# Performance work log

Measured on AMD Instinct MI355X. Metric: run time of the kernel, lower is better.

## Reference

```python
import math
import jax
import jax.numpy as jnp
from jax import lax

D_MODEL = 2048
BATCH = 4
SEQ = 4096
DEPTH = 2

GRID_W = 64
CTX_LEN = 256
BRANCH_W = D_MODEL // 2
N_BRANCH = 3
MLA_NOPE = 128
MLA_ROPE = 64
MLA_V = 128
MLA_HEADS = BRANCH_W // MLA_V
MLA_Q_LORA = 512
MLA_KV_LORA = 512
ROPE_THETA = 10000.0
Q_BLOCK = 128
RWKV_HEAD = 64
RWKV_HEADS = BRANCH_W // RWKV_HEAD
RWKV_W = BRANCH_W
RWKV_DECAY_LORA = 64
RWKV_A_LORA = 64
RWKV_GATE_LORA = 160
RWKV_CONV = 3
RWKV_GN_EPS = 64e-5
L2_EPS = 1e-12
S5_WIDTH = BRANCH_W
S5_GROUP = 16
S5_GROUPS = S5_WIDTH // S5_GROUP
S5_STATE = 64
S5_DT_MIN = 1e-3
S5_DT_MAX = 1e-1
D_FF = 4 * D_MODEL
NORM_EPS = 1e-6
IN_SPLITS = (MLA_Q_LORA, MLA_KV_LORA, MLA_ROPE,
             RWKV_W, RWKV_W, RWKV_W,
             RWKV_DECAY_LORA, RWKV_DECAY_LORA, RWKV_A_LORA, RWKV_A_LORA, RWKV_GATE_LORA,
             S5_WIDTH, N_BRANCH * D_MODEL)
N_IN = sum(IN_SPLITS)


def rms_norm(x, g, eps=NORM_EPS):
    xf = x.astype(jnp.float32)
    y = xf * lax.rsqrt(jnp.mean(xf * xf, axis=-1, keepdims=True) + eps)
    return (y * g.astype(jnp.float32)).astype(x.dtype)


def modulate(h, shift, scale):
    return h * (1.0 + scale) + shift


def split_cols(z):
    out, start = [], 0
    for n in IN_SPLITS:
        out.append(z[..., start:start + n])
        start += n
    return out


def axial_rope_tables(rows, dtype):
    row = jnp.repeat(jnp.arange(rows, dtype=jnp.float32), GRID_W)
    col = jnp.tile(jnp.arange(GRID_W, dtype=jnp.float32), rows)
    n_freq = MLA_ROPE // 4
    inv = ROPE_THETA ** (-jnp.arange(n_freq, dtype=jnp.float32) / n_freq)
    ang = jnp.concatenate([row[:, None] * inv, col[:, None] * inv], axis=-1)
    return jnp.cos(ang).astype(dtype), jnp.sin(ang).astype(dtype)


def apply_rope(x, cos, sin):
    cos = cos[None, :, None, :]
    sin = sin[None, :, None, :]
    x1, x2 = jnp.split(x, 2, axis=-1)
    return jnp.concatenate([x1 * cos - x2 * sin, x1 * sin + x2 * cos], axis=-1)


def mla_queries(cq, q_lora_g, w_uq, qn_nope_g, qn_rope_g, rope):
    b, t, _ = cq.shape
    q = (rms_norm(cq, q_lora_g) @ w_uq).reshape(b, t, MLA_HEADS, MLA_NOPE + MLA_ROPE)
    q_nope = rms_norm(q[..., :MLA_NOPE], qn_nope_g)
    q_rope = rms_norm(q[..., MLA_NOPE:], qn_rope_g)
    if rope is not None:
        q_rope = apply_rope(q_rope, rope[0], rope[1])
    return jnp.concatenate([q_nope, q_rope], axis=-1)


def mla_keys_values(ckv, kr, kv_lora_g, w_ukv, kn_nope_g, kn_rope_g, rope):
    b, t, _ = ckv.shape
    kv = (rms_norm(ckv, kv_lora_g) @ w_ukv).reshape(b, t, MLA_HEADS, MLA_NOPE + MLA_V)
    k_nope = rms_norm(kv[..., :MLA_NOPE], kn_nope_g)
    k_rope = rms_norm(kr, kn_rope_g)[:, :, None, :]
    if rope is not None:
        k_rope = apply_rope(k_rope, rope[0], rope[1])
    k = jnp.concatenate([k_nope, jnp.broadcast_to(k_rope, (b, t, MLA_HEADS, MLA_ROPE))], axis=-1)
    return k, kv[..., MLA_NOPE:]


def softmax_attend(q, k, v):
    s = jnp.einsum('bqhd,bkhd->bhqk', q, k).astype(jnp.float32) * (1.0 / math.sqrt(q.shape[-1]))
    p = jax.nn.softmax(s, axis=-1).astype(v.dtype)
    return jnp.einsum('bhqk,bkhd->bqhd', p, v)


def blocked_attend(q, k, v):
    b, t, h, d = q.shape
    nb = t // Q_BLOCK
    qb = q.reshape(b, nb, Q_BLOCK, h, d).transpose(1, 0, 2, 3, 4)
    o = lax.map(lambda qi: softmax_attend(qi, k, v), qb)
    return o.transpose(1, 0, 2, 3, 4).reshape(b, t, h * v.shape[-1])


def centred_dwconv(x, w):
    return lax.conv_general_dilated(x, w[:, None, :].astype(x.dtype), window_strides=(1,), padding='SAME',
                                    dimension_numbers=('NWC', 'WIO', 'NWC'), feature_group_count=x.shape[-1])


def rwkv7_scan(r, decay, k, v, kk, a, s0, reverse, readout):
    f32 = jnp.float32
    xs = [jnp.swapaxes(z, 0, 1).astype(f32) for z in (r, decay, k, v, kk, a)]

    def step(S, inp):
        r_t, w_t, k_t, v_t, kk_t, a_t = inp
        sa = jnp.einsum('bhij,bhj->bhi', S, -kk_t)
        S = (S * w_t[:, :, None, :] + sa[..., None] * (kk_t * a_t)[:, :, None, :]
             + v_t[..., None] * k_t[:, :, None, :])
        y = jnp.einsum('bhij,bhj->bhi', S, r_t) if readout else None
        return S, y

    s, ys = lax.scan(step, s0, xs, reverse=reverse)
    return (jnp.swapaxes(ys, 0, 1) if readout else None), s


def rwkv_branch(r, k, v, wd, ad, gd, conv_w, w0, w2, a0, a2, g2, k_k, k_a, r_k, ln_g, ln_b, s0, readout):
    b, t, _ = r.shape
    heads = lambda z: z.reshape(b, t, RWKV_HEADS, RWKV_HEAD)
    r, k, v = jnp.split(centred_dwconv(jnp.concatenate([r, k, v], axis=-1), conv_w), 3, axis=-1)
    kk = heads(k * k_k).astype(jnp.float32)
    kk = kk * lax.rsqrt(jnp.sum(kk * kk, axis=-1, keepdims=True) + L2_EPS)
    ys, states, k_reps = [], [], []
    for d in range(2):
        w_log = -jax.nn.softplus(-(w0[d] + jnp.tanh(wd[d]) @ w2[d])) - 0.5
        decay = jnp.exp(-jnp.exp(w_log))
        a = jax.nn.sigmoid(a0[d] + ad[d] @ a2[d])
        k_rep = heads(k * (1.0 + (a - 1.0) * k_a))
        y, s = rwkv7_scan(heads(r), heads(decay), k_rep, heads(v), kk, heads(a), s0[d], d == 1, readout)
        ys.append(y)
        states.append(s)
        k_reps.append(k_rep)
    if not readout:
        return None, states
    y = ys[0] + ys[1]
    mu = jnp.mean(y, axis=-1, keepdims=True)
    var = jnp.mean(jnp.square(y - mu), axis=-1, keepdims=True)
    yn = ((y - mu) * lax.rsqrt(var + RWKV_GN_EPS)).reshape(b, t, RWKV_W) * ln_g + ln_b
    k_bonus = 0.5 * (k_reps[0] + k_reps[1])
    bonus = (jnp.sum(heads(r) * k_bonus * r_k, axis=-1, keepdims=True) * heads(v)).reshape(b, t, RWKV_W)
    out = (yn + bonus) * (jax.nn.sigmoid(gd) @ g2)
    return out.astype(r.dtype), states


def s5_discretise(lam_re, lam_im, log_dt, b_re, b_im):
    f32 = jnp.float32
    lam_re, lam_im, b_re, b_im = (z.astype(f32) for z in (lam_re, lam_im, b_re, b_im))
    dt = jnp.exp(log_dt.astype(f32))[:, None]
    mag = jnp.exp(lam_re * dt)
    a_re = mag * jnp.cos(lam_im * dt)
    a_im = mag * jnp.sin(lam_im * dt)
    den = lam_re * lam_re + lam_im * lam_im
    q_re = ((a_re - 1.0) * lam_re + a_im * lam_im) / den
    q_im = (a_im * lam_re - (a_re - 1.0) * lam_im) / den
    bb_re = q_re[..., None] * b_re - q_im[..., None] * b_im
    bb_im = q_re[..., None] * b_im + q_im[..., None] * b_re
    return a_re, a_im, bb_re, bb_im


def complex_linear_combine(e1, e2):
    a1r, a1i, b1r, b1i = e1
    a2r, a2i, b2r, b2i = e2
    return (a2r * a1r - a2i * a1i, a2r * a1i + a2i * a1r,
            a2r * b1r - a2i * b1i + b2r, a2r * b1i + a2i * b1r + b2i)


def s5_states(u, a_re, a_im, bb_re, bb_im, h0, reverse):
    bu_re = jnp.einsum('gpi,tbgi->tbgp', bb_re, u)
    bu_im = jnp.einsum('gpi,tbgi->tbgp', bb_im, u)
    if h0 is not None:
        h0_re, h0_im = h0
        first = -1 if reverse else 0
        bu_re = bu_re.at[first].add(a_re * h0_re - a_im * h0_im)
        bu_im = bu_im.at[first].add(a_re * h0_im + a_im * h0_re)
    t = u.shape[0]
    a_re_t = jnp.broadcast_to(a_re, (t, 1) + a_re.shape)
    a_im_t = jnp.broadcast_to(a_im, (t, 1) + a_im.shape)
    _, _, h_re, h_im = lax.associative_scan(complex_linear_combine, (a_re_t, a_im_t, bu_re, bu_im),
                                            reverse=reverse, axis=0)
    return h_re, h_im


def s5_branch(u, lam_re, lam_im, log_dt, b_re, b_im, c_re, c_im, d_skip, glu_w, glu_b, h0, readout):
    b, t, _ = u.shape
    f32 = jnp.float32
    ut = jnp.swapaxes(u, 0, 1).astype(f32).reshape(t, b, S5_GROUPS, S5_GROUP)
    ys, finals = [], []
    for d in range(2):
        rev = d == 1
        a_re, a_im, bb_re, bb_im = s5_discretise(lam_re[d], lam_im[d], log_dt[d], b_re[d], b_im[d])
        h_re, h_im = s5_states(ut, a_re, a_im, bb_re, bb_im, None if h0 is None else h0[d], rev)
        fin = 0 if rev else -1
        finals.append((h_re[fin], h_im[fin]))
        if readout:
            ys.append(jnp.einsum('gip,tbgp->tbgi', c_re[d].astype(f32), h_re)
                      - jnp.einsum('gip,tbgp->tbgi', c_im[d].astype(f32), h_im))
    if not readout:
        return None, finals
    y = jnp.swapaxes(ys[0] + ys[1], 0, 1).reshape(b, t, S5_WIDTH) + d_skip * u.astype(f32)
    z = jax.nn.gelu(y)
    out = z * jax.nn.sigmoid(z @ glu_w.astype(f32) + glu_b)
    return out.astype(u.dtype), finals


def gated_merge(gate_logits, branches, w_branch, w_out):
    b, t, _ = gate_logits.shape
    gates = jax.nn.sigmoid(gate_logits).reshape(b, t, N_BRANCH, D_MODEL)
    proj = jnp.einsum('btnc,ncd->btnd', jnp.stack(branches, axis=2), w_branch)
    return jnp.einsum('btnd,btnd->btd', gates, proj) @ w_out


def sq_relu_mlp(h, w1, w2):
    return jnp.square(jax.nn.relu(h @ w1)) @ w2


def setup_inputs(seed: int = 0) -> dict:
    key = jax.random.key(seed)
    ks = iter(jax.random.split(key, 48))
    f32 = jnp.float32
    L, D = DEPTH, D_MODEL

    def nrm(shape, scale):
        return scale * jax.random.normal(next(ks), shape, f32)

    def gain(shape):
        return 1.0 + nrm(shape, 0.02)

    n_frac = jnp.arange(RWKV_W, dtype=f32) / (RWKV_W - 1)
# ... rest of the reference not shown
```

## Files before the change

### kernel.hip

```cpp
#include <hip/hip_runtime.h>
#include <hip/hip_cooperative_groups.h>
#include <stdint.h>
#include <cstdio>
namespace cg = cooperative_groups;

#ifndef MULTI_LAUNCH
#define MULTI_LAUNCH 0
#endif

typedef unsigned short bf16;
using bf16x8 = __attribute__((ext_vector_type(8))) short;
using f32x4 = __attribute__((ext_vector_type(4))) float;
using f32x16 = __attribute__((ext_vector_type(16))) float;

#define DEV __device__ __forceinline__
constexpr int NT = 512, NW = 8;

constexpr int DM = 2048, ML = 16384, MC = 1024, MT = 17408, NIN = 11744, DFF = 8192, NKEY = 4352;
constexpr int C_CQ = 0, C_CKV = 512, C_KR = 1024, C_R = 1088, C_WD = 4160, C_AD = 4288, C_GD = 4416, C_U = 4576, C_GATE = 5600;

constexpr size_t OW_IN = 0;
constexpr size_t OW_UQ = OW_IN + (size_t)NIN * 2048;
constexpr size_t OW_UKV = OW_UQ + 1536 * 512;
constexpr size_t OW_W2 = OW_UKV + 2048 * 512;
// ... 122 lines not shown
    __syncthreads();
    {
      int c = tidv;
      int nn = c >> 3, kc = c & 7;
      if (n0 + nn < N && k0 + kc * 8 < dK) {
        uint4 o;
        o.x = pack2(t[(kc * 8 + 0) * 65 + nn], t[(kc * 8 + 1) * 65 + nn]);
        o.y = pack2(t[(kc * 8 + 2) * 65 + nn], t[(kc * 8 + 3) * 65 + nn]);
        o.z = pack2(t[(kc * 8 + 4) * 65 + nn], t[(kc * 8 + 5) * 65 + nn]);
        o.w = pack2(t[(kc * 8 + 6) * 65 + nn], t[(kc * 8 + 7) * 65 + nn]);
        *(uint4*)(dst + (size_t)(n0 + nn) * dK + k0 + kc * 8) = o;
      }
    }
  }
}

DEV void phase_convw(int tidv, int bidv, const Params& p, int l, char* smem) {
  bf16* wb = (bf16*)(p.ws + B_WB);
  convT(tidv, bidv, p.in[8] + (size_t)l * 2048 * NIN, wb + OW_IN, 2048, NIN, nullptr, smem);
  convT(tidv, bidv, p.in[40] + (size_t)l * 2048 * 8192, wb + OW_M1, 2048, 8192, nullptr, smem);
  convT(tidv, bidv, p.in[41] + (size_t)l * 8192 * 2048, wb + OW_M2, 8192, 2048, nullptr, smem);
  for (int n = 0; n < 3; n++)
    convT(tidv, bidv, p.in[38] + (size_t)(l * 3 + n) * 1024 * 2048, wb + OW_BR + (size_t)n * 2048 * 1024, 1024, 2048, nullptr, smem);
  convT(tidv, bidv, p.in[39] + (size_t)l * 2048 * 2048, wb + OW_OUT, 2048, 2048, nullptr, smem);
  convT(tidv, bidv, p.in[11] + (size_t)l * 512 * 1536, wb + OW_UQ, 512, 1536, p.in[9] + l * 512, smem);
  convT(tidv, bidv, p.in[12] + (size_t)l * 512 * 2048, wb + OW_UKV, 512, 2048, p.in[10] + l * 512, smem);
  convT(tidv, bidv, p.in[36] + (size_t)l * 1024 * 1024, wb + OW_GLU, 1024, 1024, nullptr, smem);
  for (int d = 0; d < 2; d++) {
    convT(tidv, bidv, p.in[19] + (size_t)(l * 2 + d) * 64 * 1024, wb + OW_W2 + (size_t)d * 65536, 64, 1024, nullptr, smem);
    convT(tidv, bidv, p.in[21] + (size_t)(l * 2 + d) * 64 * 1024, wb + OW_A2 + (size_t)d * 65536, 64, 1024, nullptr, smem);
  }
  convT(tidv, bidv, p.in[22] + (size_t)l * 160 * 1024, wb + OW_G2, 160, 1024, nullptr, smem, 192);
}

DEV void phase_norm(int tidv, int bidv, const float* xlat, const float* xctx, const float* g, const float* mod, int shOff, int scOff, bf16* H, int nrows) {
  int wave = tidv >> 6, lane = tidv & 63;
  for (int row = bidv * NW + wave; row < nrows; row += gridDim.x * NW) {
    const float* x = row < ML ? xlat + (size_t)row * 2048 : xctx + (size_t)(row - ML) * 2048;
    int b = row < ML ? (row >> 12) : 4;
    const float* sh = mod + b * 12288 + shOff;
    const float* sc = mod + b * 12288 + scOff;
    float4 v[8];
    float ss = 0.f;
#pragma unroll
    for (int i = 0; i < 8; i++) {
      v[i] = *(const float4*)(x + i * 256 + lane * 4);
      ss += v[i].x * v[i].x + v[i].y * v[i].y + v[i].z * v[i].z + v[i].w * v[i].w;
    }
    ss = wsum(ss);
    float rinv = rsqrtf(ss * (1.f / 2048.f) + 1e-6f);
#pragma unroll
    for (int i = 0; i < 8; i++) {
      int c = i * 256 + lane * 4;
      float4 g4 = *(const float4*)(g + c), s4 = *(const float4*)(sc + c), h4 = *(const float4*)(sh + c);
      float y0 = v[i].x * rinv * g4.x * (1.f + s4.x) + h4.x;
      float y1 = v[i].y * rinv * g4.y * (1.f + s4.y) + h4.y;
      float y2 = v[i].z * rinv * g4.z * (1.f + s4.z) + h4.z;
      float y3 = v[i].w * rinv * g4.w * (1.f + s4.w) + h4.w;
      uint2 o;
      o.x = pack2(y0, y1);
      o.y = pack2(y2, y3);
      *(uint2*)(H + (size_t)row * 2048 + c) = o;
    }
  }
}

constexpr int LDT = 72;
constexpr int GA_BYTES = 256 * LDT * 2;
constexpr int GSTAGE = 512 * LDT * 2;
constexpr int SM_RINV = 2 * GSTAGE;
constexpr int SM_ITEM = SM_RINV + 1024;
constexpr int LDS_BYTES = SM_ITEM + 16;
DEV float sumsq8(uint4 r) {
  float s = 0.f, x;
  x = bf2f((bf16)(r.x & 0xffff)); s += x * x; x = bf2f((bf16)(r.x >> 16)); s += x * x;
  x = bf2f((bf16)(r.y & 0xffff)); s += x * x; x = bf2f((bf16)(r.y >> 16)); s += x * x;
  x = bf2f((bf16)(r.z & 0xffff)); s += x * x; x = bf2f((bf16)(r.z >> 16)); s += x * x;
  x = bf2f((bf16)(r.w & 0xffff)); s += x * x; x = bf2f((bf16)(r.w >> 16)); s += x * x;
  return s;
}

template <bool ROWNORM>
DEV void gemm_mainloop(int tidv, int bidv, const bf16* __restrict__ A, int lda, bool amap, const bf16* __restrict__ Bt, int K, int N, int m0, int n0,
                       char* smem, f32x4 (&acc)[8][4]) {
  float* srinv = (float*)(smem + SM_RINV);
  const int tid = tidv, lane = tid & 63, wave = tid >> 6;
  const int wm = wave >> 2, wn = wave & 3;
  const int lr = tid >> 3, kc = tid & 7;
  const char* abase = (const char*)(A + (size_t)m0 * lda);
  const char* bbase = (const char*)(Bt + (size_t)n0 * K);
  const uint32_t voa = (uint32_t)(lr * lda + kc * 8) * 2u;
  const uint32_t astep = (uint32_t)(64 * lda) * 2u;
  int nr0 = n0 + lr; if (nr0 > N - 1) nr0 = N - 1;
  int nr1 = n0 + lr + 64; if (nr1 > N - 1) nr1 = N - 1;
  int nr2 = n0 + lr + 128; if (nr2 > N - 1) nr2 = N - 1;
  int nr3 = n0 + lr + 192; if (nr3 > N - 1) nr3 = N - 1;
  const uint32_t vob0 = (uint32_t)((nr0 - n0) * K + kc * 8) * 2u;
  const uint32_t vob1 = (uint32_t)((nr1 - n0) * K + kc * 8) * 2u;
  const uint32_t vob2 = (uint32_t)((nr2 - n0) * K + kc * 8) * 2u;
  const uint32_t vob3 = (uint32_t)((nr3 - n0) * K + kc * 8) * 2u;
  const uint32_t lds_st = (uint32_t)(lr * LDT + kc * 8) * 2u;
  const int nk = K >> 6;
  uint4 xa0, xa1, xa2, xa3, xb0, xb1, xb2, xb3;
  float ss0 = 0.f, ss1 = 0.f, ss2 = 0.f, ss3 = 0.f;
#define G_LOAD(KT)                                                         \
  {                                                                        \
    const int k0_ = (KT) << 6;                                             \
    const int ka_ = amap ? ((k0_ >> 7) * 192 + (k0_ & 127)) : k0_;         \
    xa0 = *(const uint4*)(abase + (size_t)ka_ * 2 + voa);                  \
    xa1 = *(const uint4*)(abase + (size_t)ka_ * 2 + astep + voa);          \
    xa2 = *(const uint4*)(abase + (size_t)ka_ * 2 + 2 * astep + voa);      \
    xa3 = *(const uint4*)(abase + (size_t)ka_ * 2 + 3 * astep + voa);      \
    xb0 = *(const uint4*)(bbase + (size_t)k0_ * 2 + vob0);                 \
    xb1 = *(const uint4*)(bbase + (size_t)k0_ * 2 + vob1);                 \
    xb2 = *(const uint4*)(bbase + (size_t)k0_ * 2 + vob2);                 \
    xb3 = *(const uint4*)(bbase + (size_t)k0_ * 2 + vob3);                 \
  }
#define G_STORE(SN)                                                  \
  *(uint4*)((SN) + lds_st) = xa0;                                    \
  *(uint4*)((SN) + 1 * (64 * LDT * 2) + lds_st) = xa1;               \
  *(uint4*)((SN) + 2 * (64 * LDT * 2) + lds_st) = xa2;               \
  *(uint4*)((SN) + 3 * (64 * LDT * 2) + lds_st) = xa3;               \
  *(uint4*)((SN) + GA_BYTES + lds_st) = xb0;                         \
  *(uint4*)((SN) + GA_BYTES + 1 * (64 * LDT * 2) + lds_st) = xb1;    \
  *(uint4*)((SN) + GA_BYTES + 2 * (64 * LDT * 2) + lds_st) = xb2;    \
  *(uint4*)((SN) + GA_BYTES + 3 * (64 * LDT * 2) + lds_st) = xb3;    \
  if (ROWNORM) { ss0 += sumsq8(xa0); ss1 += sumsq8(xa1); ss2 += sumsq8(xa2); ss3 += sumsq8(xa3); }
  const uint32_t fa = (uint32_t)((wm * 128 + (lane & 15)) * LDT + (lane >> 4) * 8) * 2u;
  const uint32_t fb = (uint32_t)GA_BYTES + (uint32_t)((wn * 64 + (lane & 15)) * LDT + (lane >> 4) * 8) * 2u;
  const int nkm = nk - 1;
  G_LOAD(0)
  __syncthreads();
  G_STORE(smem)
  G_LOAD((1 < nkm ? 1 : nkm))
  __syncthreads();
  for (int kt = 0; kt < nk; kt++) {
    const char* st = smem + (kt & 1) * GSTAGE;
#pragma unroll
    for (int ks = 0; ks < 2; ks++) {
      bf16x8 af[8], bfr[4];
#pragma unroll
      for (int i = 0; i < 8; i++) af[i] = *(const bf16x8*)(st + fa + i * (16 * LDT * 2) + ks * 64);
#pragma unroll
      for (int j = 0; j < 4; j++) bfr[j] = *(const bf16x8*)(st + fb + j * (16 * LDT * 2) + ks * 64);
#pragma unroll
      for (int i = 0; i < 8; i++)
#pragma unroll
        for (int j = 0; j < 4; j++) acc[i][j] = __builtin_amdgcn_mfma_f32_16x16x32_bf16(bfr[j], af[i], acc[i][j], 0, 0, 0);
      __builtin_amdgcn_sched_barrier(0);
    }
    if (kt + 1 < nk) {
      char* sn = smem + ((kt + 1) & 1) * GSTAGE;
      G_STORE(sn)
    }
    G_LOAD((kt + 2 < nkm ? kt + 2 : nkm))
    __syncthreads();
  }
  if (ROWNORM) {
    float v;
    v = ss0; v += __shfl_xor(v, 1); v += __shfl_xor(v, 2); v += __shfl_xor(v, 4); if (kc == 0) srinv[lr] = rsqrtf(v / (float)K + 1e-6f);
    v = ss1; v += __shfl_xor(v, 1); v += __shfl_xor(v, 2); v += __shfl_xor(v, 4); if (kc == 0) srinv[lr + 64] = rsqrtf(v / (float)K + 1e-6f);
    v = ss2; v += __shfl_xor(v, 1); v += __shfl_xor(v, 2); v += __shfl_xor(v, 4); if (kc == 0) srinv[lr + 128] = rsqrtf(v / (float)K + 1e-6f);
    v = ss3; v += __shfl_xor(v, 1); v += __shfl_xor(v, 2); v += __shfl_xor(v, 4); if (kc == 0) srinv[lr + 192] = rsqrtf(v / (float)K + 1e-6f);
    __syncthreads();
  }
#undef G_LOAD
#undef G_STORE
}

DEV void zero_acc(f32x4 (&acc)[8][4]) {
#pragma unroll
  for (int i = 0; i < 8; i++)
#pragma unroll
    for (int j = 0; j < 4; j++) acc[i][j] = f32x4{0.f, 0.f, 0.f, 0.f};
}

template <class F>
DEV void epi_loop(int tidv, int bidv, f32x4 (&acc)[8][4], int m0, int n0, int N, F f) {
  const int lane = tidv & 63, wave = tidv >> 6;
  const int wm = wave >> 2, wn = wave & 3;
#pragma unroll
  for (int i = 0; i < 8; i++) {
    const int lrow = wm * 128 + i * 16 + (lane & 15);
#pragma unroll
    for (int j = 0; j < 4; j++) {
      int col = n0 + wn * 64 + j * 16 + (lane >> 4) * 4;
      if (col < N) f(m0 + lrow, lrow, col, acc[i][j]);
    }
    __builtin_amdgcn_sched_barrier(0);
  }
}

DEV uint2 pack4(f32x4 v) {
  uint2 o;
  o.x = pack2(v[0], v[1]);
  o.y = pack2(v[2], v[3]);
  return o;
}
DEV f32x4 unpack4(uint2 u) {
  f32x4 v;
  v[0] = bf2f((bf16)(u.x & 0xffff)); v[1] = bf2f((bf16)(u.x >> 16));
  v[2] = bf2f((bf16)(u.y & 0xffff)); v[3] = bf2f((bf16)(u.y >> 16));
  return v;
}

enum { G_IN = 0, G_UQ, G_UKV, G_W2, G_A2, G_G2, G_GLU, G_OUT, G_M1, G_M2, G_MG0, G_MG1, G_MG2 };

template <int MODE>
DEV void run_gemm(int tidv, int bidv, const Params& p, int l, char* smem, const bf16* A, int lda, const bf16* Bt, int K, int N, int M, int aux,
                  const float* xin_lat, const float* xin_ctx, float* xout_lat, float* xout_ctx) {
  const int nt = (N + 255) >> 8, mt = M >> 8;
  char* ws = p.ws;
  bf16* Z = (bf16*)(ws + B_ZB);
  const float* srinv = (const float*)(smem + SM_RINV);
  const float* mod = (const float*)(ws + B_MOD) + (size_t)l * 5 * 12288;
  for (int tile = bidv; tile < nt * mt; tile += gridDim.x) {
    int m0 = (tile / nt) << 8, n0 = (tile % nt) << 8;
    f32x4 acc[8][4];
    zero_acc(acc);
    gemm_mainloop<(MODE == G_UQ || MODE == G_UKV)>(tidv, bidv, A, lda, MODE == G_MG0, Bt, K, N, m0, n0, smem, acc);
    epi_loop(tidv, bidv, acc, m0, n0, N, [&](int row, int lrow, int col, f32x4 v) {
      if constexpr (MODE == G_IN) {
        f32x4 o = v;
        if (col >= C_GATE || (col >= C_GD && col < C_U)) {
#pragma unroll
          for (int r = 0; r < 4; r++) o[r] = sigmoidf_(v[r]);
        } else if (col >= C_WD && col < C_AD) {
#pragma unroll
          for (int r = 0; r < 4; r++) o[r] = tanhf(v[r]);
        }
        *(uint2*)(Z + (size_t)row * NIN + col) = pack4(o);
      } else if constexpr (MODE == G_UQ) {
        float ri = srinv[lrow];
        *(uint2*)((bf16*)(ws + B_QB) + (size_t)row * 1536 + col) = pack4(v * ri);
      } else if constexpr (MODE == G_UKV) {
        float ri = srinv[lrow];
        f32x4 o = v * ri;
        int h = col >> 8, c = col & 255;
        if (c < 128) {
          *(uint2*)((bf16*)(ws + B_KN) + (size_t)row * 1024 + h * 128 + c) = pack4(o);
        } else {
          int b, kp;
          if (row < ML) { b = row >> 12; kp = row & 4095; } else { int r2 = row - ML; b = r2 >> 8; kp = 4096 + (r2 & 255); }
          bf16* vt = (bf16*)(ws + B_VT) + ((size_t)((b * 8 + h) * 128 + (c - 128))) * NKEY + kp;
#pragma unroll
          for (int r = 0; r < 4; r++) vt[(size_t)r * NKEY] = f2bf(o[r]);
        }
      } else if constexpr (MODE == G_W2) {
        float4 w0 = *(const float4*)(p.in[18] + (l * 2 + aux) * 1024 + col);
        f32x4 o;
        o[0] = 0.60653066f * sigmoidf_(w0.x + v[0]);
        o[1] = 0.60653066f * sigmoidf_(w0.y + v[1]);
        o[2] = 0.60653066f * sigmoidf_(w0.z + v[2]);
        o[3] = 0.60653066f * sigmoidf_(w0.w + v[3]);
        *(uint2*)((bf16*)(ws + B_HB + (size_t)aux * SZ1K) + (size_t)row * 1024 + col) = pack4(o);
      } else if constexpr (MODE == G_A2) {
        float4 a0 = *(const float4*)(p.in[20] + (l * 2 + aux) * 1024 + col);
        f32x4 o;
        o[0] = sigmoidf_(a0.x + v[0]);
        o[1] = sigmoidf_(a0.y + v[1]);
        o[2] = sigmoidf_(a0.z + v[2]);
        o[3] = sigmoidf_(a0.w + v[3]);
        *(uint2*)((bf16*)(ws + (aux ? B_AB : B_AF)) + (size_t)row * 1024 + col) = pack4(o);
      } else if constexpr (MODE == G_G2) {
        *(uint2*)((bf16*)(ws + B_GB) + (size_t)row * 1024 + col) = pack4(v);
      } else if constexpr (MODE == G_GLU) {
        f32x4 zz = unpack4(*(const uint2*)((const bf16*)(ws + B_SY) + (size_t)row * 1024 + col));
        float4 gb = *(const float4*)(p.in[37] + l * 1024 + col);
        f32x4 o;
        o[0] = zz[0] * sigmoidf_(v[0] + gb.x);
        o[1] = zz[1] * sigmoidf_(v[1] + gb.y);
        o[2] = zz[2] * sigmoidf_(v[2] + gb.z);
        o[3] = zz[3] * sigmoidf_(v[3] + gb.w);
        *(uint2*)(Z + (size_t)row * NIN + col) = pack4(o);
      } else if constexpr (MODE == G_OUT) {
        int b = row < ML ? (row >> 12) : 4;
        float4 g = *(const float4*)(mod + b * 12288 + 4096 + col);
        const float* xi = row < ML ? xin_lat + (size_t)row * 2048 : xin_ctx + (size_t)(row - ML) * 2048;
        float* xo = row < ML ? xout_lat + (size_t)row * 2048 : xout_ctx + (size_t)(row - ML) * 2048;
        float4 x = *(const float4*)(xi + col);
        x.x += g.x * v[0]; x.y += g.y * v[1]; x.z += g.z * v[2]; x.w += g.w * v[3];
        *(float4*)(xo + col) = x;
      } else if constexpr (MODE == G_M1) {
        f32x4 o;
#pragma unroll
        for (int r = 0; r < 4; r++) { float t = fmaxf(v[r], 0.f); o[r] = t * t; }
        *(uint2*)(Z + (size_t)row * DFF + col) = pack4(o);
      } else if constexpr (MODE == G_MG0 || MODE == G_MG1 || MODE == G_MG2) {
        constexpr int nb = MODE - G_MG0;
        bf16* MG = (bf16*)(ws + B_HB);
        f32x4 g = unpack4(*(const uint2*)(Z + (size_t)row * NIN + C_GATE + nb * 2048 + col));
        f32x4 o = g * v;
        if constexpr (nb > 0) o += unpack4(*(const uint2*)(MG + (size_t)row * 2048 + col));
        *(uint2*)(MG + (size_t)row * 2048 + col) = pack4(o);
      } else if constexpr (MODE == G_M2) {
        int b = row < ML ? (row >> 12) : 4;
        float4 g = *(const float4*)(mod + b * 12288 + 10240 + col);
        float* xo = row < ML ? xout_lat + (size_t)row * 2048 : xout_ctx + (size_t)(row - ML) * 2048;
        float4 x = *(const float4*)(xo + col);
        x.x += g.x * v[0]; x.y += g.y * v[1]; x.z += g.z * v[2]; x.w += g.w * v[3];
        *(float4*)(xo + col) = x;
      }
    });
  }
}

DEV void phase_mla_post(int tidv, int bidv, const Params& p, int l) {
  char* ws = p.ws;
  const float* qng = p.in[13] + l * 128;
  const float* qrg = p.in[14] + l * 64;
  const float* kng = p.in[15] + l * 128;
  const float* krg = p.in[16] + l * 64;
  bf16* QB = (bf16*)(ws + B_QB);
  bf16* KN = (bf16*)(ws + B_KN);
  bf16* KR = (bf16*)(ws + B_KR);
  const bf16* Z = (const bf16*)(ws + B_ZB);
  const int wave = tidv >> 6, lane = tidv & 63;
  const float QS = 1.4426950408889634f * 0.07216878364870322f;
  const int idx = lane & 31;
  const float inv = powf(10000.f, -(float)(idx & 15) / 16.f);
  const float gq0 = qng[2 * lane], gq1 = qng[2 * lane + 1], gk0 = kng[2 * lane], gk1 = kng[2 * lane + 1];
  const float gqr = qrg[lane], gkr = krg[lane];
  for (int row = bidv * NW + wave; row < MT; row += gridDim.x * NW) {
    bool lat = row < ML;
    int t = row & 4095;
    float pos = (idx < 16) ? (float)(t >> 6) : (float)(t & 63);
    float ang = pos * inv;
    float cs = 1.f, sn = 0.f;
    if (lat) { cs = cosf(ang); sn = sinf(ang); }
#pragma unroll 1
    for (int h = 0; h < 8; h++) {
      bf16* q = QB + (size_t)row * 1536 + h * 192;
      uint32_t u = *(const uint32_t*)(q + 2 * lane);
      float x0 = bf2f((bf16)(u & 0xffff)), x1 = bf2f((bf16)(u >> 16));
      float ss = wsum(x0 * x0 + x1 * x1);
      float rinv = rsqrtf(ss * (1.f / 128.f) + 1e-6f) * QS;
      *(uint32_t*)(q + 2 * lane) = pack2(x0 * rinv * gq0, x1 * rinv * gq1);
      float xr = bf2f(q[128 + lane]);
      float ss2 = wsum(xr * xr);
      float y = xr * rsqrtf(ss2 * (1.f / 64.f) + 1e-6f) * gqr;
      float yp = __shfl_xor(y, 32);
      float o = lane < 32 ? (y * cs - yp * sn) : (yp * sn + y * cs);
      q[128 + lane] = f2bf(o * QS);
      bf16* k = KN + (size_t)row * 1024 + h * 128;
      uint32_t uk = *(const uint32_t*)(k + 2 * lane);
      float k0 = bf2f((bf16)(uk & 0xffff)), k1 = bf2f((bf16)(uk >> 16));
      float ssk = wsum(k0 * k0 + k1 * k1);
      float rk = rsqrtf(ssk * (1.f / 128.f) + 1e-6f);
      *(uint32_t*)(k + 2 * lane) = pack2(k0 * rk * gk0, k1 * rk * gk1);
    }
    {
      float xr = bf2f(Z[(size_t)row * NIN + C_KR + lane]);
      float ss2 = wsum(xr * xr);
      float y = xr * rsqrtf(ss2 * (1.f / 64.f) + 1e-6f) * gkr;
      float yp = __shfl_xor(y, 32);
      float o = lane < 32 ? (y * cs - yp * sn) : (yp * sn + y * cs);
      KR[(size_t)row * 64 + lane] = f2bf(o);
    }
  }
}

DEV void step_row(int s, int d, int b, int& row, int& tau, int& len) {
  if (s < 256) { tau = d ? 255 - s : s; len = 256; row = ML + b * 256 + tau; }
  else { int q = s - 256; tau = d ? 4095 - q : q; len = 4096; row = b * 4096 + tau; }
}

struct RwPre { bf16 r0, r1, r2, k0, k1, k2, v0, v1, v2, a, e; };

DEV void rwkv_fetch(RwPre& q, const bf16* Z, const bf16* AD, const bf16* ED, int s, int d, int b, int ch) {
  int row, tau, len;
  step_row(s, d, b, row, tau, len);
  const bf16* z = Z + (size_t)row * NIN + C_R + ch;
  q.r1 = z[0]; q.k1 = z[1024]; q.v1 = z[2048];
  q.r0 = 0; q.k0 = 0; q.v0 = 0; q.r2 = 0; q.k2 = 0; q.v2 = 0;
  if (tau > 0) { const bf16* zm = z - NIN; q.r0 = zm[0]; q.k0 = zm[1024]; q.v0 = zm[2048]; }
  if (tau < len - 1) { const bf16* zp = z + NIN; q.r2 = zp[0]; q.k2 = zp[1024]; q.v2 = zp[2048]; }
  q.a = AD[(size_t)row * 1024 + ch];
  q.e = ED[(size_t)row * 1024 + ch];
}

typedef float f2v __attribute__((ext_vector_type(2)));
DEV float dpp_hmirror(float v) {
  int i = __float_as_int(v);
  return __int_as_float(__builtin_amdgcn_update_dpp(i, i, 0x141, 0xF, 0xF, false));
}
DEV f2v lo2(float4 v) { return f2v{v.x, v.y}; }
// ... 355 lines not shown
  const bf16* AF = (const bf16*)(ws + B_AF);
  const bf16* AB = (const bf16*)(ws + B_AB);
  bf16* GB = (bf16*)(ws + B_GB);
  const int nitem = M * 16;
  for (int it = bidv * NW + wave; it < nitem; it += gridDim.x * NW) {
    int row = it >> 4, h = it & 15;
    int ch = h * 64 + lane;
    int tau, len;
    if (row < ML) { tau = row & 4095; len = 4096; } else { tau = (row - ML) & 255; len = 256; }
    size_t o = (size_t)row * 1024 + ch;
    float y = bf2f(YF[o]) + bf2f(YB[o]);
    float mu = wsum(y) * (1.f / 64.f);
    float dv = y - mu;
    float var = wsum(dv * dv) * (1.f / 64.f);
    float yn = dv * rsqrtf(var + 64e-5f) * p.in[26][l * 1024 + ch] + p.in[27][l * 1024 + ch];
    const bf16* z = Z + (size_t)row * NIN + C_R + ch;
    float r1 = bf2f(z[0]), k1 = bf2f(z[1024]), v1 = bf2f(z[2048]);
    float r0 = 0.f, k0 = 0.f, v0 = 0.f, r2 = 0.f, k2 = 0.f, v2 = 0.f;
    if (tau > 0) { const bf16* zm = z - NIN; r0 = bf2f(zm[0]); k0 = bf2f(zm[1024]); v0 = bf2f(zm[2048]); }
    if (tau < len - 1) { const bf16* zp = z + NIN; r2 = bf2f(zp[0]); k2 = bf2f(zp[1024]); v2 = bf2f(zp[2048]); }
    float rr = cw[ch] * r0 + cw[3072 + ch] * r1 + cw[6144 + ch] * r2;
    float kk = cw[1024 + ch] * k0 + cw[3072 + 1024 + ch] * k1 + cw[6144 + 1024 + ch] * k2;
    float vv = cw[2048 + ch] * v0 + cw[3072 + 2048 + ch] * v1 + cw[6144 + 2048 + ch] * v2;
    float am = 0.5f * (bf2f(AF[o]) + bf2f(AB[o]));
    float kbon = kk * (1.f + (am - 1.f) * p.in[24][l * 1024 + ch]);
    float s = wsum(rr * kbon * p.in[25][l * 1024 + ch]);
    float outv = (yn + s * vv) * bf2f(GB[o]);
    GB[o] = f2bf(outv);
  }
  bf16* SY = (bf16*)(ws + B_SY);
  const float* dsk = p.in[35] + l * 1024;
  const int n4 = M * 256;
  for (int i = bidv * NT + tidv; i < n4; i += gridDim.x * NT) {
    int row = i >> 8, c = (i & 255) * 4;
    uint2 a = *(const uint2*)(SY + (size_t)row * 1024 + c);
    uint2 bq = *(const uint2*)(Z + (size_t)row * NIN + c);
    uint2 u = *(const uint2*)(Z + (size_t)row * NIN + C_U + c);
    float4 dd = *(const float4*)(dsk + c);
    float y0 = bf2f((bf16)(a.x & 0xffff)) + bf2f((bf16)(bq.x & 0xffff)) + dd.x * bf2f((bf16)(u.x & 0xffff));
    float y1 = bf2f((bf16)(a.x >> 16)) + bf2f((bf16)(bq.x >> 16)) + dd.y * bf2f((bf16)(u.x >> 16));
    float y2 = bf2f((bf16)(a.y & 0xffff)) + bf2f((bf16)(bq.y & 0xffff)) + dd.z * bf2f((bf16)(u.y & 0xffff));
    float y3 = bf2f((bf16)(a.y >> 16)) + bf2f((bf16)(bq.y >> 16)) + dd.w * bf2f((bf16)(u.y >> 16));
    uint2 o;
    o.x = pack2(gelu_tanh(y0), gelu_tanh(y1));
    o.y = pack2(gelu_tanh(y2), gelu_tanh(y3));
    *(uint2*)(SY + (size_t)row * 1024 + c) = o;
  }
}

constexpr int NPH = 25;

DEV void run_phase(int tidv, int bidv, const Params& p, int ph, char* smem, int dry) {
  char* ws = p.ws;
#ifndef ONLY_S
  if (ph == 0) {
    if (bidv == 0 && tidv < 4) ((int*)(ws + B_CNT))[tidv] = 0;
    phase_mod(tidv, bidv, p, smem);
    phase_convw(tidv, bidv, p, 0, smem);
    return;
  }
#endif
  const int l = (ph - 1) / 12, s = (ph - 1) % 12;
#ifdef ONLY_S
  if (s != ONLY_S) return;
#endif
  const bf16* wb = (const bf16*)(ws + B_WB);
  const float* mod = (const float*)(ws + B_MOD) + (size_t)l * 5 * 12288;
  float* XC = (float*)(ws + B_XC);
  const float* xin_lat = l == 0 ? p.in[0] : p.out;
  const float* xin_ctx = l == 0 ? p.in[2] : XC;
  bf16* HB = (bf16*)(ws + B_HB);
  bf16* Z = (bf16*)(ws + B_ZB);
  bf16* H2 = (bf16*)(ws + B_KN);
  const int Mpost = l == 0 ? MT : ML;
  switch (s) {
    case 0:
      if (l == 1) phase_convw(tidv, bidv, p, 1, smem);
      phase_norm(tidv, bidv, xin_lat, xin_ctx, p.in[6] + l * 2048, mod, 0, 2048, HB, MT);
      break;
    case 1:
      run_gemm<G_IN>(tidv, bidv, p, l, smem, HB, 2048, wb + OW_IN, 2048, NIN, MT, 0, nullptr, nullptr, nullptr, nullptr);
      break;
    case 2:
      run_gemm<G_UKV>(tidv, bidv, p, l, smem, Z + C_CKV, NIN, wb + OW_UKV, 512, 2048, MT, 0, nullptr, nullptr, nullptr, nullptr);
      run_gemm<G_UQ>(tidv, bidv, p, l, smem, Z + C_CQ, NIN, wb + OW_UQ, 512, 1536, MT, 0, nullptr, nullptr, nullptr, nullptr);
      run_gemm<G_G2>(tidv, bidv, p, l, smem, Z + C_GD, NIN, wb + OW_G2, 192, 1024, MT, 0, nullptr, nullptr, nullptr, nullptr);
      for (int d = 0; d < 2; d++) {
        run_gemm<G_W2>(tidv, bidv, p, l, smem, Z + C_WD + 64 * d, NIN, wb + OW_W2 + (size_t)d * 65536, 64, 1024, MT, d, nullptr, nullptr, nullptr, nullptr);
        run_gemm<G_A2>(tidv, bidv, p, l, smem, Z + C_AD + 64 * d, NIN, wb + OW_A2 + (size_t)d * 65536, 64, 1024, MT, d, nullptr, nullptr, nullptr, nullptr);
      }
      break;
    case 3: phase_mla_post(tidv, bidv, p, l); break;
    case 4: phase_mixers(tidv, bidv, p, l, smem, dry); break;
    case 5: phase_post(tidv, bidv, p, l, Mpost); break;
    case 6:
      run_gemm<G_GLU>(tidv, bidv, p, l, smem, (const bf16*)(ws + B_SY), 1024, wb + OW_GLU, 1024, 1024, Mpost, 0, nullptr, nullptr, nullptr, nullptr);
      break;
    case 7:
      run_gemm<G_MG0>(tidv, bidv, p, l, smem, (const bf16*)(ws + B_QB), 1536, wb + OW_BR, 1024, 2048, Mpost, 0, nullptr, nullptr, nullptr, nullptr);
      run_gemm<G_MG1>(tidv, bidv, p, l, smem, (const bf16*)(ws + B_GB), 1024, wb + OW_BR + (size_t)2048 * 1024, 1024, 2048, Mpost, 0, nullptr, nullptr, nullptr, nullptr);
      run_gemm<G_MG2>(tidv, bidv, p, l, smem, Z, NIN, wb + OW_BR + (size_t)2 * 2048 * 1024, 1024, 2048, Mpost, 0, nullptr, nullptr, nullptr, nullptr);
      break;
    case 8:
      run_gemm<G_OUT>(tidv, bidv, p, l, smem, HB, 2048, wb + OW_OUT, 2048, 2048, Mpost, 0, xin_lat, xin_ctx, p.out, XC);
      break;
    case 9:
      phase_norm(tidv, bidv, p.out, XC, p.in[7] + l * 2048, mod, 6144, 8192, H2, Mpost);
      break;
    case 10:
      run_gemm<G_M1>(tidv, bidv, p, l, smem, H2, 2048, wb + OW_M1, 2048, 8192, Mpost, 0, nullptr, nullptr, nullptr, nullptr);
      break;
    case 11:
      run_gemm<G_M2>(tidv, bidv, p, l, smem, Z, 8192, wb + OW_M2, 8192, 2048, Mpost, 0, nullptr, nullptr, p.out, XC);
      break;
  }
}

__global__ void __launch_bounds__(NT) fwd_megakernel(Params p, int ph0, int ph1, int dryflag) {
  extern __shared__ __attribute__((aligned(16))) char smem[];
  for (int ph = ph0; ph < ph1; ph++) {
    int tidv = threadIdx.x, bidv = blockIdx.x;
    asm volatile("" : "+v"(tidv));
    asm volatile("" : "+s"(bidv));
#ifdef PROBE_MASK
    if (dryflag && ((ph == 0 && (PROBE_MASK & 0x1000)) || (ph > 0 && ((PROBE_MASK >> ((ph - 1) % 12)) & 1)))) {
      run_phase(tidv, bidv, p, ph, smem, dryflag);
      cg::this_grid().sync();
    }
#endif
    run_phase(tidv, bidv, p, ph, smem, 0);
    if (ph + 1 < ph1) cg::this_grid().sync();
  }
}

extern "C" void kernel_launch(void* const* d_in, const int* in_sizes, int n_in, void* d_out, int out_size, void* d_ws, size_t ws_size,
                              hipStream_t stream) {
  static int grid_blocks = 0;
  if (!grid_blocks) {
    int dev = 0, cus = 0, per_cu = 0;
    (void)hipGetDevice(&dev);
    (void)hipDeviceGetAttribute(&cus, hipDeviceAttributeMultiprocessorCount, dev);
    if (hipFuncSetAttribute((const void*)fwd_megakernel, hipFuncAttributeMaxDynamicSharedMemorySize, LDS_BYTES) != hipSuccess) {
      fprintf(stderr, "hipFuncSetAttribute(%d B dynamic LDS) failed\n", LDS_BYTES);
      return;
    }
    if (hipOccupancyMaxActiveBlocksPerMultiprocessor(&per_cu, (const void*)fwd_megakernel, NT, LDS_BYTES) != hipSuccess || per_cu < 1) {
      fprintf(stderr, "occupancy query failed / kernel not resident\n");
      return;
    }
    grid_blocks = cus;
  }
  Params p{};
  for (int i = 0; i < 42; i++) p.in[i] = (const float*)d_in[i];
  p.out = (float*)d_out;
  p.ws = (char*)d_ws;
  if (ws_size < B_END + (8u << 20)) { fprintf(stderr, "workspace too small\n"); return; }
  int ph0 = 0, ph1 = NPH;
  int dryflag = 1;
  void* args[] = {&p, &ph0, &ph1, &dryflag};
  hipError_t e = hipLaunchCooperativeKernel((void*)fwd_megakernel, dim3(grid_blocks), dim3(NT), args, LDS_BYTES, stream);
  if (e != hipSuccess) fprintf(stderr, "cooperative launch failed: %s (grid %d)\n", hipGetErrorString(e), grid_blocks);
}
```

Measured before the change: 12.42 ms.

## Move GEMM mainloop to 32x32 MFMA with pipelined fragments and LDS-staged epilogue

The shared GEMM mainloop now uses 32x32x16 bf16 MFMA on a 4x2 grid of 16-wide accumulators instead of 16x16x32 on an 8x4 grid. LDS fragment reads are interleaved with the MFMA groups using sched barriers, and the next global tile is stored and prefetched between them. For the RMS row norm, sums of squares are computed in a separate upfront pass over A, which removes that work from the inner loop but reads A a second time. The IN, GLU and M1 epilogues stage bf16 output tiles in LDS and write them out as coalesced 16-byte rows. The clamping of B rows at the N edge is removed, so the last partial tile reads past N rows, and PH2_ONLY compile-time switches are added for profiling.

```diff
diff --git a/kernel.hip b/kernel.hip
--- a/kernel.hip
+++ b/kernel.hip
@@ -228,7 +228,7 @@
 
 template <bool ROWNORM>
 DEV void gemm_mainloop(int tidv, int bidv, const bf16* __restrict__ A, int lda, bool amap, const bf16* __restrict__ Bt, int K, int N, int m0, int n0,
-                       char* smem, f32x4 (&acc)[8][4]) {
+                       char* smem, f32x16 (&acc)[4][2]) {
   float* srinv = (float*)(smem + SM_RINV);
   const int tid = tidv, lane = tid & 63, wave = tid >> 6;
   const int wm = wave >> 2, wn = wave & 3;
@@ -237,18 +237,11 @@
   const char* bbase = (const char*)(Bt + (size_t)n0 * K);
   const uint32_t voa = (uint32_t)(lr * lda + kc * 8) * 2u;
   const uint32_t astep = (uint32_t)(64 * lda) * 2u;
-  int nr0 = n0 + lr; if (nr0 > N - 1) nr0 = N - 1;
-  int nr1 = n0 + lr + 64; if (nr1 > N - 1) nr1 = N - 1;
-  int nr2 = n0 + lr + 128; if (nr2 > N - 1) nr2 = N - 1;
-  int nr3 = n0 + lr + 192; if (nr3 > N - 1) nr3 = N - 1;
-  const uint32_t vob0 = (uint32_t)((nr0 - n0) * K + kc * 8) * 2u;
-  const uint32_t vob1 = (uint32_t)((nr1 - n0) * K + kc * 8) * 2u;
-  const uint32_t vob2 = (uint32_t)((nr2 - n0) * K + kc * 8) * 2u;
-  const uint32_t vob3 = (uint32_t)((nr3 - n0) * K + kc * 8) * 2u;
+  const uint32_t vob0 = (uint32_t)(lr * K + kc * 8) * 2u;
+  const uint32_t bstep = (uint32_t)(64 * K) * 2u;
   const uint32_t lds_st = (uint32_t)(lr * LDT + kc * 8) * 2u;
   const int nk = K >> 6;
   uint4 xa0, xa1, xa2, xa3, xb0, xb1, xb2, xb3;
-  float ss0 = 0.f, ss1 = 0.f, ss2 = 0.f, ss3 = 0.f;
 #define G_LOAD(KT)                                                         \
   {                                                                        \
     const int k0_ = (KT) << 6;                                             \
@@ -258,9 +251,9 @@
     xa2 = *(const uint4*)(abase + (size_t)ka_ * 2 + 2 * astep + voa);      \
     xa3 = *(const uint4*)(abase + (size_t)ka_ * 2 + 3 * astep + voa);      \
     xb0 = *(const uint4*)(bbase + (size_t)k0_ * 2 + vob0);                 \
-    xb1 = *(const uint4*)(bbase + (size_t)k0_ * 2 + vob1);                 \
-    xb2 = *(const uint4*)(bbase + (size_t)k0_ * 2 + vob2);                 \
-    xb3 = *(const uint4*)(bbase + (size_t)k0_ * 2 + vob3);                 \
+    xb1 = *(const uint4*)(bbase + (size_t)k0_ * 2 + bstep + vob0);         \
+    xb2 = *(const uint4*)(bbase + (size_t)k0_ * 2 + 2 * bstep + vob0);     \
+    xb3 = *(const uint4*)(bbase + (size_t)k0_ * 2 + 3 * bstep + vob0);     \
   }
 #define G_STORE(SN)                                                  \
   *(uint4*)((SN) + lds_st) = xa0;                                    \
@@ -270,68 +263,114 @@
   *(uint4*)((SN) + GA_BYTES + lds_st) = xb0;                         \
   *(uint4*)((SN) + GA_BYTES + 1 * (64 * LDT * 2) + lds_st) = xb1;    \
   *(uint4*)((SN) + GA_BYTES + 2 * (64 * LDT * 2) + lds_st) = xb2;    \
-  *(uint4*)((SN) + GA_BYTES + 3 * (64 * LDT * 2) + lds_st) = xb3;    \
-  if (ROWNORM) { ss0 += sumsq8(xa0); ss1 += sumsq8(xa1); ss2 += sumsq8(xa2); ss3 += sumsq8(xa3); }
-  const uint32_t fa = (uint32_t)((wm * 128 + (lane & 15)) * LDT + (lane >> 4) * 8) * 2u;
-  const uint32_t fb = (uint32_t)GA_BYTES + (uint32_t)((wn * 64 + (lane & 15)) * LDT + (lane >> 4) * 8) * 2u;
+  *(uint4*)((SN) + GA_BYTES + 3 * (64 * LDT * 2) + lds_st) = xb3;
+  const uint32_t fa = (uint32_t)((wm * 128 + (lane & 31)) * LDT + (lane >> 5) * 8) * 2u;
+  const uint32_t fb = (uint32_t)GA_BYTES + (uint32_t)((wn * 64 + (lane & 31)) * LDT + (lane >> 5) * 8) * 2u;
   const int nkm = nk - 1;
+  if (ROWNORM) {
+    __syncthreads();
+#pragma unroll 1
+    for (int i = 0; i < 4; i++) {
+      float ss = 0.f;
+      for (int kk = 0; kk < nk; kk++) ss += sumsq8(*(const uint4*)(abase + (size_t)kk * 128 + i * astep + voa));
+      ss += __shfl_xor(ss, 1); ss += __shfl_xor(ss, 2); ss += __shfl_xor(ss, 4);
+      if (kc == 0) srinv[lr + 64 * i] = rsqrtf(ss / (float)K + 1e-6f);
+    }
+  }
   G_LOAD(0)
   __syncthreads();
   G_STORE(smem)
   G_LOAD((1 < nkm ? 1 : nkm))
   __syncthreads();
+#define G_FRAG(P, ST, KS)                                                            \
+  P##a0 = *(const bf16x8*)((ST) + fa + 0 * (32 * LDT * 2) + (KS) * 32);                \
+  P##a1 = *(const bf16x8*)((ST) + fa + 1 * (32 * LDT * 2) + (KS) * 32);                \
+  P##a2 = *(const bf16x8*)((ST) + fa + 2 * (32 * LDT * 2) + (KS) * 32);                \
+  P##a3 = *(const bf16x8*)((ST) + fa + 3 * (32 * LDT * 2) + (KS) * 32);                \
+  P##b0 = *(const bf16x8*)((ST) + fb + 0 * (32 * LDT * 2) + (KS) * 32);                \
+  P##b1 = *(const bf16x8*)((ST) + fb + 1 * (32 * LDT * 2) + (KS) * 32);
+#define G_MMA(P)                                                                              \
+  acc[0][0] = __builtin_amdgcn_mfma_f32_32x32x16_bf16(P##b0, P##a0, acc[0][0], 0, 0, 0);      \
+  acc[0][1] = __builtin_amdgcn_mfma_f32_32x32x16_bf16(P##b1, P##a0, acc[0][1], 0, 0, 0);      \
+  acc[1][0] = __builtin_amdgcn_mfma_f32_32x32x16_bf16(P##b0, P##a1, acc[1][0], 0, 0, 0);      \
+  acc[1][1] = __builtin_amdgcn_mfma_f32_32x32x16_bf16(P##b1, P##a1, acc[1][1], 0, 0, 0);      \
+  acc[2][0] = __builtin_amdgcn_mfma_f32_32x32x16_bf16(P##b0, P##a2, acc[2][0], 0, 0, 0);      \
+  acc[2][1] = __builtin_amdgcn_mfma_f32_32x32x16_bf16(P##b1, P##a2, acc[2][1], 0, 0, 0);      \
+  acc[3][0] = __builtin_amdgcn_mfma_f32_32x32x16_bf16(P##b0, P##a3, acc[3][0], 0, 0, 0);      \
+  acc[3][1] = __builtin_amdgcn_mfma_f32_32x32x16_bf16(P##b1, P##a3, acc[3][1], 0, 0, 0);
+  bf16x8 pa0, pa1, pa2, pa3, pb0, pb1, qa0, qa1, qa2, qa3, qb0, qb1;
+#pragma unroll 1
   for (int kt = 0; kt < nk; kt++) {
     const char* st = smem + (kt & 1) * GSTAGE;
-#pragma unroll
-    for (int ks = 0; ks < 2; ks++) {
-      bf16x8 af[8], bfr[4];
-#pragma unroll
-      for (int i = 0; i < 8; i++) af[i] = *(const bf16x8*)(st + fa + i * (16 * LDT * 2) + ks * 64);
-#pragma unroll
-      for (int j = 0; j < 4; j++) bfr[j] = *(const bf16x8*)(st + fb + j * (16 * LDT * 2) + ks * 64);
-#pragma unroll
-      for (int i = 0; i < 8; i++)
-#pragma unroll
-        for (int j = 0; j < 4; j++) acc[i][j] = __builtin_amdgcn_mfma_f32_16x16x32_bf16(bfr[j], af[i], acc[i][j], 0, 0, 0);
-      __builtin_amdgcn_sched_barrier(0);
-    }
-    if (kt + 1 < nk) {
-      char* sn = smem + ((kt + 1) & 1) * GSTAGE;
-      G_STORE(sn)
-    }
-    G_LOAD((kt + 2 < nkm ? kt + 2 : nkm))
-    __syncthreads();
-  }
-  if (ROWNORM) {
-    float v;
-    v = ss0; v += __shfl_xor(v, 1); v += __shfl_xor(v, 2); v += __shfl_xor(v, 4); if (kc == 0) srinv[lr] = rsqrtf(v / (float)K + 1e-6f);
-    v = ss1; v += __shfl_xor(v, 1); v += __shfl_xor(v, 2); v += __shfl_xor(v, 4); if (kc == 0) srinv[lr + 64] = rsqrtf(v / (float)K + 1e-6f);
-    v = ss2; v += __shfl_xor(v, 1); v += __shfl_xor(v, 2); v += __shfl_xor(v, 4); if (kc == 0) srinv[lr + 128] = rsqrtf(v / (float)K + 1e-6f);
-    v = ss3; v += __shfl_xor(v, 1); v += __shfl_xor(v, 2); v += __shfl_xor(v, 4); if (kc == 0) srinv[lr + 192] = rsqrtf(v / (float)K + 1e-6f);
-    __syncthreads();
-  }
+    char* sn = smem + ((kt + 1) & 1) * GSTAGE;
+    if (!ROWNORM) {
+      G_FRAG(p, st, 0)
+      G_FRAG(q, st, 1)
+      __builtin_amdgcn_sched_barrier(0);
+      G_MMA(p)
+      __builtin_amdgcn_sched_barrier(0);
+      G_FRAG(p, st, 2)
+      __builtin_amdgcn_sched_barrier(0);
+      G_MMA(q)
+      __builtin_amdgcn_sched_barrier(0);
+      G_FRAG(q, st, 3)
+      if (kt + 1 < nk) { G_STORE(sn) }
+      G_LOAD((kt + 2 < nkm ? kt + 2 : nkm))
+      __builtin_amdgcn_sched_barrier(0);
+      G_MMA(p)
+      __builtin_amdgcn_sched_barrier(0);
+      G_MMA(q)
+    } else {
+      G_FRAG(p, st, 0)
+      __builtin_amdgcn_sched_barrier(0);
+      G_MMA(p)
+      __builtin_amdgcn_sched_barrier(0);
+      G_FRAG(p, st, 1)
+      __builtin_amdgcn_sched_barrier(0);
+      G_MMA(p)
+      __builtin_amdgcn_sched_barrier(0);
+      G_FRAG(p, st, 2)
+      if (kt + 1 < nk) { G_STORE(sn) }
+      G_LOAD((kt + 2 < nkm ? kt + 2 : nkm))
+      __builtin_amdgcn_sched_barrier(0);
+      G_MMA(p)
+      __builtin_amdgcn_sched_barrier(0);
+      G_FRAG(p, st, 3)
+      __builtin_amdgcn_sched_barrier(0);
+      G_MMA(p)
+    }
+    __syncthreads();
+  }
+#undef G_FRAG
+#undef G_MMA
 #undef G_LOAD
 #undef G_STORE
 }
 
-DEV void zero_acc(f32x4 (&acc)[8][4]) {
-#pragma unroll
-  for (int i = 0; i < 8; i++)
-#pragma unroll
-    for (int j = 0; j < 4; j++) acc[i][j] = f32x4{0.f, 0.f, 0.f, 0.f};
+DEV void zero_acc(f32x16 (&acc)[4][2]) {
+#pragma unroll
+  for (int i = 0; i < 4; i++)
+#pragma unroll
+    for (int j = 0; j < 2; j++)
+#pragma unroll
+      for (int e = 0; e < 16; e++) acc[i][j][e] = 0.f;
 }
 
 template <class F>
-DEV void epi_loop(int tidv, int bidv, f32x4 (&acc)[8][4], int m0, int n0, int N, F f) {
+DEV void epi_loop(int tidv, int bidv, f32x16 (&acc)[4][2], int m0, int n0, int N, F f) {
   const int lane = tidv & 63, wave = tidv >> 6;
   const int wm = wave >> 2, wn = wave & 3;
 #pragma unroll
-  for (int i = 0; i < 8; i++) {
-    const int lrow = wm * 128 + i * 16 + (lane & 15);
-#pragma unroll
-    for (int j = 0; j < 4; j++) {
-      int col = n0 + wn * 64 + j * 16 + (lane >> 4) * 4;
-      if (col < N) f(m0 + lrow, lrow, col, acc[i][j]);
+  for (int i = 0; i < 4; i++) {
+    const int lrow = wm * 128 + i * 32 + (lane & 31);
+#pragma unroll
+    for (int j = 0; j < 2; j++) {
+#pragma unroll
+      for (int g = 0; g < 4; g++) {
+        int col = n0 + wn * 64 + j * 32 + 8 * g + 4 * (lane >> 5);
+        f32x4 v = {acc[i][j][4 * g], acc[i][j][4 * g + 1], acc[i][j][4 * g + 2], acc[i][j][4 * g + 3]};
+        if (col < N) f(m0 + lrow, lrow, col, v);
+      }
     }
     __builtin_amdgcn_sched_barrier(0);
   }
@@ -362,7 +401,7 @@
   const float* mod = (const float*)(ws + B_MOD) + (size_t)l * 5 * 12288;
   for (int tile = bidv; tile < nt * mt; tile += gridDim.x) {
     int m0 = (tile / nt) << 8, n0 = (tile % nt) << 8;
-    f32x4 acc[8][4];
+    f32x16 acc[4][2];
     zero_acc(acc);
     gemm_mainloop<(MODE == G_UQ || MODE == G_UKV)>(tidv, bidv, A, lda, MODE == G_MG0, Bt, K, N, m0, n0, smem, acc);
     epi_loop(tidv, bidv, acc, m0, n0, N, [&](int row, int lrow, int col, f32x4 v) {
@@ -375,7 +414,7 @@
 #pragma unroll
           for (int r = 0; r < 4; r++) o[r] = tanhf(v[r]);
         }
-        *(uint2*)(Z + (size_t)row * NIN + col) = pack4(o);
+        *(uint2*)(smem + ((size_t)lrow * 264 + (col - n0)) * 2) = pack4(o);
       } else if constexpr (MODE == G_UQ) {
         float ri = srinv[lrow];
         *(uint2*)((bf16*)(ws + B_QB) + (size_t)row * 1536 + col) = pack4(v * ri);
@@ -418,7 +457,7 @@
         o[1] = zz[1] * sigmoidf_(v[1] + gb.y);
         o[2] = zz[2] * sigmoidf_(v[2] + gb.z);
         o[3] = zz[3] * sigmoidf_(v[3] + gb.w);
-        *(uint2*)(Z + (size_t)row * NIN + col) = pack4(o);
+        *(uint2*)(smem + ((size_t)lrow * 264 + (col - n0)) * 2) = pack4(o);
       } else if constexpr (MODE == G_OUT) {
         int b = row < ML ? (row >> 12) : 4;
         float4 g = *(const float4*)(mod + b * 12288 + 4096 + col);
@@ -431,7 +470,7 @@
         f32x4 o;
 #pragma unroll
         for (int r = 0; r < 4; r++) { float t = fmaxf(v[r], 0.f); o[r] = t * t; }
-        *(uint2*)(Z + (size_t)row * DFF + col) = pack4(o);
+        *(uint2*)(smem + ((size_t)lrow * 264 + (col - n0)) * 2) = pack4(o);
       } else if constexpr (MODE == G_MG0 || MODE == G_MG1 || MODE == G_MG2) {
         constexpr int nb = MODE - G_MG0;
         bf16* MG = (bf16*)(ws + B_HB);
@@ -448,6 +487,20 @@
         *(float4*)(xo + col) = x;
       }
     });
+    if constexpr (MODE == G_IN || MODE == G_GLU || MODE == G_M1) {
+      bf16* dst;
+      int ld;
+      if constexpr (MODE == G_IN || MODE == G_GLU) { dst = Z; ld = NIN; }
+      else { dst = Z; ld = DFF; }
+      __syncthreads();
+#pragma unroll 4
+      for (int it = 0; it < 16; it++) {
+        int c = it * NT + tidv;
+        int r = c >> 5, ch = c & 31;
+        int col = n0 + ch * 8;
+        if (col < N) *(uint4*)(dst + (size_t)(m0 + r) * ld + col) = *(const uint4*)(smem + ((size_t)r * 264 + ch * 8) * 2);
+      }
+    }
   }
 }
 
@@ -969,13 +1022,21 @@
       run_gemm<G_IN>(tidv, bidv, p, l, smem, HB, 2048, wb + OW_IN, 2048, NIN, MT, 0, nullptr, nullptr, nullptr, nullptr);
       break;
     case 2:
+#if !defined(PH2_ONLY) || PH2_ONLY == 0
       run_gemm<G_UKV>(tidv, bidv, p, l, smem, Z + C_CKV, NIN, wb + OW_UKV, 512, 2048, MT, 0, nullptr, nullptr, nullptr, nullptr);
+#endif
+#if !defined(PH2_ONLY) || PH2_ONLY == 1
       run_gemm<G_UQ>(tidv, bidv, p, l, smem, Z + C_CQ, NIN, wb + OW_UQ, 512, 1536, MT, 0, nullptr, nullptr, nullptr, nullptr);
+#endif
+#if !defined(PH2_ONLY) || PH2_ONLY == 2
       run_gemm<G_G2>(tidv, bidv, p, l, smem, Z + C_GD, NIN, wb + OW_G2, 192, 1024, MT, 0, nullptr, nullptr, nullptr, nullptr);
+#endif
+#if !defined(PH2_ONLY) || PH2_ONLY == 3
       for (int d = 0; d < 2; d++) {
         run_gemm<G_W2>(tidv, bidv, p, l, smem, Z + C_WD + 64 * d, NIN, wb + OW_W2 + (size_t)d * 65536, 64, 1024, MT, d, nullptr, nullptr, nullptr, nullptr);
         run_gemm<G_A2>(tidv, bidv, p, l, smem, Z + C_AD + 64 * d, NIN, wb + OW_A2 + (size_t)d * 65536, 64, 1024, MT, d, nullptr, nullptr, nullptr, nullptr);
       }
+#endif
       break;
     case 3: phase_mla_post(tidv, bidv, p, l); break;
     case 4: phase_mixers(tidv, bidv, p, l, smem, dry); break;
```

Measured after the change: 12.28 ms. No clear change (-1.2%).
